# Performance work log

Measured on AMD Instinct MI355X. Metric: run time of the kernel, lower is better.

## Reference

```python
import math
import jax, jax.numpy as jnp
from jax import lax

D_MODEL = 1024
BATCH = 8
SEQ = 4096
DEPTH = 2
DEC_BATCH = 128
DEC_SEQ = 1
PAST_LEN = 16384

HEAD_DIM = 64
N_HEADS = 8
N_KV_HEADS = 2
GQA_GROUP = N_HEADS // N_KV_HEADS
ATTN_WIDTH = N_HEADS * HEAD_DIM
KV_WIDTH = N_KV_HEADS * HEAD_DIM
WINDOW = 128
BLOCK = WINDOW
POOL_SIZES = (2, 4, 8, 16)
POOL_GROUP_WIDTH = 128
POOL_WIDTH = len(POOL_SIZES) * POOL_GROUP_WIDTH
POOL_STATE = max(POOL_SIZES) - 1
MIX_WIDTH = ATTN_WIDTH + POOL_WIDTH
IN_WIDTH = ATTN_WIDTH + 2 * KV_WIDTH + POOL_WIDTH
D_FF = 2816
N_BUCKETS = 32
MAX_DISTANCE = 128
N_SUBLAYERS = 3
N_MOD = 3 * N_SUBLAYERS
EPS = 1e-6


def rms_norm(x, g):
    xf = x.astype(jnp.float32)
    y = xf * lax.rsqrt(jnp.mean(xf * xf, axis=-1, keepdims=True) + EPS)
    return (y * g.astype(jnp.float32)).astype(x.dtype)


def swiglu(h, wg, wu, wd):
    return (jax.nn.silu(h @ wg) * (h @ wu)) @ wd


def t5_bucket(dist):
    n = jnp.maximum(dist, 0)
    max_exact = N_BUCKETS // 2
    nf = jnp.maximum(n, 1).astype(jnp.float32)
    large = max_exact + (jnp.log(nf / max_exact) / math.log(MAX_DISTANCE / max_exact)
                         * (N_BUCKETS - max_exact)).astype(jnp.int32)
    large = jnp.minimum(large, N_BUCKETS - 1)
    return jnp.where(n < max_exact, n, large)


def window_attention(q, k, v, key_valid, offset, sinks, rel_bias):
    B, N, Q = q.shape[:3]
    K = k.shape[2]
    qg = q.reshape(B, N, Q, N_KV_HEADS, GQA_GROUP, HEAD_DIM)
    s = jnp.einsum("bnqkgd,bnskd->bnkgqs", qg, k,
                   preferred_element_type=jnp.float32) * (HEAD_DIM ** -0.5)
    dist = jnp.arange(Q)[:, None] + offset - jnp.arange(K)[None, :]
    bias = rel_bias[t5_bucket(dist)].astype(jnp.float32)
    bias = bias.transpose(2, 0, 1).reshape(N_KV_HEADS, GQA_GROUP, Q, K)
    valid = ((dist >= 0) & (dist <= WINDOW))[None] & key_valid[:, None, :]
    s = jnp.where(valid[None, :, None, None], s + bias, -jnp.inf)
    sink = sinks.astype(jnp.float32).reshape(N_KV_HEADS, GQA_GROUP, 1, 1)
    m = jnp.maximum(jnp.max(s, axis=-1, keepdims=True), sink)
    p = jnp.exp(s - m)
    denom = jnp.sum(p, axis=-1, keepdims=True) + jnp.exp(sink - m)
    o = jnp.einsum("bnkgqs,bnskd->bnqkgd", (p / denom).astype(v.dtype), v)
    return o.reshape(B, N, Q, ATTN_WIDTH)


def prompt_attention(q, k, v, sinks, rel_bias):
    B, S = q.shape[:2]
    nb = S // BLOCK
    qb = q.reshape(B, nb, BLOCK, N_HEADS, HEAD_DIM)
    kb = k.reshape(B, nb, BLOCK, N_KV_HEADS, HEAD_DIM)
    vb = v.reshape(B, nb, BLOCK, N_KV_HEADS, HEAD_DIM)

    def with_prev(xb):
        prev = jnp.pad(xb, ((0, 0), (1, 0), (0, 0), (0, 0), (0, 0)))[:, :-1]
        return jnp.concatenate([prev, xb], axis=2)

    key_valid = jnp.concatenate(
        [jnp.broadcast_to(jnp.arange(nb)[:, None] > 0, (nb, BLOCK)),
         jnp.ones((nb, BLOCK), dtype=bool)], axis=1)
    o = window_attention(qb, with_prev(kb), with_prev(vb), key_valid, BLOCK, sinks, rel_bias)
    return o.reshape(B, S, ATTN_WIDTH)


def multiscale_pool(u_ext, pos0, n_prev, pool_w, pool_scale):
    L = u_ext.shape[1]
    uf = u_ext.astype(jnp.float32)
    cs = jnp.cumsum(uf, axis=1)
    pos = pos0 + jnp.arange(L)
    outs = []
    for g, w in enumerate(POOL_SIZES):
        lo, hi = g * POOL_GROUP_WIDTH, (g + 1) * POOL_GROUP_WIDTH
        cg = cs[..., lo:hi]
        lagged = jnp.pad(cg, ((0, 0), (w, 0), (0, 0)))[:, :L]
        count = jnp.minimum(pos + 1, w).astype(jnp.float32)[None, :, None]
        pooled = (cg - lagged) / count - uf[..., lo:hi]
        pooled = pooled[:, n_prev:].astype(u_ext.dtype)
        outs.append(pooled @ pool_w[g])
    return jnp.concatenate(outs, axis=-1) * pool_scale


def split_projection(z):
    return jnp.split(z, [ATTN_WIDTH, ATTN_WIDTH + KV_WIDTH, ATTN_WIDTH + 2 * KV_WIDTH], axis=-1)


def run_trunk(x, c, mixer, w_ada, b_ada, norm_gain, w_in, w_out,
              ffn1_wg, ffn1_wu, ffn1_wd, ffn2_wg, ffn2_wu, ffn2_wd, final_gain):
    states = []
    for l in range(DEPTH):
        mod = (jax.nn.silu(c) @ w_ada[l] + b_ada[l]).reshape(c.shape[0], 1, N_MOD, D_MODEL)

        def modulate(h, i):
            return rms_norm(h, norm_gain[l, i]) * (1 + mod[:, :, 3 * i + 1]) + mod[:, :, 3 * i]

        def gate(i):
            return mod[:, :, 3 * i + 2]

        x = x + 0.5 * gate(0) * swiglu(modulate(x, 0), ffn1_wg[l], ffn1_wu[l], ffn1_wd[l])
        z = modulate(x, 1) @ w_in[l]
        mixed, st = mixer(l, z)
        x = x + gate(1) * (mixed @ w_out[l])
        x = x + 0.5 * gate(2) * swiglu(modulate(x, 2), ffn2_wg[l], ffn2_wu[l], ffn2_wd[l])
        states.append(st)
    return rms_norm(x, final_gain), states


def setup_inputs(seed: int = 0) -> dict:
    key = jax.random.key(seed)
    ks = jax.random.split(key, 24)
    f32 = jnp.float32
    nrm = lambda k, shape, s: jax.random.normal(k, shape, f32) * s
    return {
        "x_prompt": nrm(ks[0], (BATCH, SEQ, D_MODEL), 1.0),
        "x_sample": nrm(ks[1], (DEC_BATCH, DEC_SEQ, D_MODEL), 1.0),
        "c_prompt": nrm(ks[2], (BATCH, D_MODEL), 1.0),
        "c_sample": nrm(ks[3], (DEC_BATCH, D_MODEL), 1.0),
        "cache_k": nrm(ks[4], (DEPTH, DEC_BATCH, WINDOW, N_KV_HEADS, HEAD_DIM), 1.0),
        "cache_v": nrm(ks[5], (DEPTH, DEC_BATCH, WINDOW, N_KV_HEADS, HEAD_DIM), 1.0),
        "state_pool": nrm(ks[6], (DEPTH, DEC_BATCH, POOL_STATE, POOL_WIDTH), 1.0),
        "w_ada": nrm(ks[7], (DEPTH, D_MODEL, N_MOD * D_MODEL), D_MODEL ** -0.5),
        "b_ada": nrm(ks[8], (DEPTH, N_MOD * D_MODEL), 0.02),
        "norm_gain": 1.0 + nrm(ks[9], (DEPTH, N_SUBLAYERS, D_MODEL), 0.02),
        "w_in": nrm(ks[10], (DEPTH, D_MODEL, IN_WIDTH), D_MODEL ** -0.5),
        "w_out": nrm(ks[11], (DEPTH, MIX_WIDTH, D_MODEL), MIX_WIDTH ** -0.5),
        "sinks": nrm(ks[12], (DEPTH, N_HEADS), 1.0),
        "rel_bias": nrm(ks[13], (N_BUCKETS, N_HEADS), 0.5),
        "pool_w": nrm(ks[14], (DEPTH, len(POOL_SIZES), POOL_GROUP_WIDTH, POOL_GROUP_WIDTH),
                      POOL_GROUP_WIDTH ** -0.5),
        "pool_scale": 1.0 + nrm(ks[15], (DEPTH, POOL_WIDTH), 0.1),
        "ffn1_wg": nrm(ks[16], (DEPTH, D_MODEL, D_FF), D_MODEL ** -0.5),
        "ffn1_wu": nrm(ks[17], (DEPTH, D_MODEL, D_FF), D_MODEL ** -0.5),
        "ffn1_wd": nrm(ks[18], (DEPTH, D_FF, D_MODEL), D_FF ** -0.5),
        "ffn2_wg": nrm(ks[19], (DEPTH, D_MODEL, D_FF), D_MODEL ** -0.5),
        "ffn2_wu": nrm(ks[20], (DEPTH, D_MODEL, D_FF), D_MODEL ** -0.5),
        "ffn2_wd": nrm(ks[21], (DEPTH, D_FF, D_MODEL), D_FF ** -0.5),
        "final_gain": 1.0 + nrm(ks[22], (D_MODEL,), 0.02),
    }


def reference(x_prompt, x_sample, c_prompt, c_sample, cache_k, cache_v, state_pool,
              w_ada, b_ada, norm_gain, w_in, w_out, sinks, rel_bias, pool_w, pool_scale,
              ffn1_wg, ffn1_wu, ffn1_wd, ffn2_wg, ffn2_wu, ffn2_wd, final_gain):

    def prompt_mixer(l, z):
        B, S = z.shape[:2]
        q, k, v, u = split_projection(z)
        k = k.reshape(B, S, N_KV_HEADS, HEAD_DIM)
        v = v.reshape(B, S, N_KV_HEADS, HEAD_DIM)
        attn = prompt_attention(q.reshape(B, S, N_HEADS, HEAD_DIM), k, v, sinks[l], rel_bias)
        pool = multiscale_pool(u, 0, 0, pool_w[l], pool_scale[l])
        return (jnp.concatenate([attn, pool], axis=-1),
                (k[:, -WINDOW:], v[:, -WINDOW:], u[:, -POOL_STATE:]))

    def sample_mixer(l, z):
        B, T = z.shape[:2]
        q, k, v, u = split_projection(z)
        k_all = jnp.concatenate([cache_k[l], k.reshape(B, T, N_KV_HEADS, HEAD_DIM)], axis=1)
        v_all = jnp.concatenate([cache_v[l], v.reshape(B, T, N_KV_HEADS, HEAD_DIM)], axis=1)
        key_valid = jnp.ones((1, WINDOW + T), dtype=bool)
        attn = window_attention(q.reshape(B, 1, T, N_HEADS, HEAD_DIM), k_all[:, None],
                                v_all[:, None], key_valid, WINDOW, sinks[l], rel_bias)[:, 0]
        u_ext = jnp.concatenate([state_pool[l], u], axis=1)
        pool = multiscale_pool(u_ext, PAST_LEN - POOL_STATE, POOL_STATE, pool_w[l], pool_scale[l])
        return (jnp.concatenate([attn, pool], axis=-1),
                (k_all[:, -WINDOW:], v_all[:, -WINDOW:], u_ext[:, -POOL_STATE:]))

    y_prompt, st_p = run_trunk(x_prompt, c_prompt, prompt_mixer, w_ada, b_ada, norm_gain, w_in,
                               w_out, ffn1_wg, ffn1_wu, ffn1_wd, ffn2_wg, ffn2_wu, ffn2_wd,
                               final_gain)
    y_sample, st_s = run_trunk(x_sample, c_sample, sample_mixer, w_ada, b_ada, norm_gain, w_in,
                               w_out, ffn1_wg, ffn1_wu, ffn1_wd, ffn2_wg, ffn2_wu, ffn2_wd,
                               final_gain)
    new_k_prompt = jnp.stack([s[0] for s in st_p])
    new_v_prompt = jnp.stack([s[1] for s in st_p])
    new_pool_prompt = jnp.stack([s[2] for s in st_p])
    new_k_sample = jnp.stack([s[0] for s in st_s])
    new_v_sample = jnp.stack([s[1] for s in st_s])
    new_pool_sample = jnp.stack([s[2] for s in st_s])
    return (y_prompt, y_sample, new_k_prompt, new_v_prompt, new_pool_prompt,
            new_k_sample, new_v_sample, new_pool_sample)
```

## Files before the change

kernel.hip:

```cpp
#include <hip/hip_runtime.h>
#include <hip/hip_cooperative_groups.h>
#include <cstdio>
#include <cstdint>
namespace cg = cooperative_groups;
namespace pg8 {
#define PG8_LAS __attribute__((address_space(3)))
typedef unsigned short bf16_t;
typedef short bf16x8 __attribute__((ext_vector_type(8)));
typedef float f32x4 __attribute__((ext_vector_type(4)));
typedef unsigned u32x4 __attribute__((ext_vector_type(4)));
constexpr int BM = 256, BK = 64, HALF = 128, HTB = HALF * BK * 2  , STAGE_BYTES = 8 * HTB, NXCD = 8, WGM = 8;

__host__ __device__ __forceinline__ int lds_byte(int r, int c) { const int st = (r >> 4) * 2 + (c >> 5), rr = r & 15, cc = c & 31, ob = rr * 64 + cc * 2; return st * 1024 + (ob ^ (((ob >> 9) & 1) << 5)); }
__host__ __device__ __forceinline__ void stage_rc(int b, int& R, int& C) { const int st = b / 1024, sb = b % 1024, swz = sb ^ (((sb >> 9) & 1) << 5); R = (st >> 1) * 16 + swz / 64; C = (st & 1) * 32 + (swz % 64) / 2; }
__host__ __device__ __forceinline__ int perm32(int rho) { const int n = rho >> 4, i = rho & 15; return 8 * (i >> 2) + 4 * n + (i & 3); }

struct Unit { int pm, pn, k0; };
struct Gemm { const bf16_t* A; const bf16_t* Bt; int M, N, K; };

struct StaticOrder {
    static constexpr bool SPLIT = false;
    int nM, nN, nwg, G, c;
    __host__ __device__ void init(int M, int N, int G_, int c_, int K_ = 1024, int half_pm_ = -1) { nM = M / BM; nN = N / BM; nwg = nM * nN; G = G_; c = c_; (void)K_; (void)half_pm_; }
    __host__ __device__ bool next(int i, Unit& u) const {
// ... 107 lines not shown
            for (int b = 0; b < 2; ++b)
#pragma unroll
                for (int m = 0; m < 4; ++m)
#pragma unroll
                    for (int n = 0; n < 2; ++n) acc[a][b][m][n] = (f32x4){0.f, 0.f, 0.f, 0.f};
        cur = nxt; cA = nA; cB = nB; ++ui;
        if constexpr (ALIGN_EPI) { if (wr == 1) PG8_BAR; }
    }
    PG8_WAIT_V(0);
    if constexpr (!ALIGN_EPI) { if (wr == 0) PG8_BAR; }
    PG8_BAR;
    if constexpr (Epi::AFTER_DRAIN) { E.fused(acc, cur, wr, wc, fr, fq, lds, wid, lane); S.done(cur); }
#undef PG8_SA
#undef PG8_SB
#undef PG8_STAGE
#undef PG8_LDA
#undef PG8_LDB
#undef PG8_MMA
#undef PG8_WAIT_V
#undef PG8_WAIT_L
#undef PG8_BAR
#undef PG8_SCHED
}
}
#ifndef PG8_SP2
#define PG8_SP2 true
#endif
#ifndef PG8_ALIGN
#define PG8_ALIGN true
#endif
#ifndef N_LAUNCH_PER_PHASE
#define N_LAUNCH_PER_PHASE 0
#endif

#define DI __device__ __forceinline__
#define LAS __attribute__((address_space(3)))
typedef unsigned short bf16_t;
typedef short bf16x8 __attribute__((ext_vector_type(8)));
typedef short s16x4 __attribute__((ext_vector_type(4)));
typedef float f32x4 __attribute__((ext_vector_type(4)));
typedef float f32x2 __attribute__((ext_vector_type(2)));
typedef float f32x16 __attribute__((ext_vector_type(16)));
typedef unsigned u32x4 __attribute__((ext_vector_type(4)));
typedef unsigned u32x2 __attribute__((ext_vector_type(2)));
typedef __bf16 bf16x2_t __attribute__((ext_vector_type(2)));

constexpr int TP = 32768, TS = 128, TT = TP + TS, MPAD = 33024;
constexpr int DM = 1024, FF = 2816, INW = 1280, NMOD = 9216, MODLD = 2 * NMOD;
constexpr int SEQ = 4096;
constexpr float EPS = 1e-6f, LOG2E = 1.4426950408889634f, C2 = 0.125f * 1.4426950408889634f;
constexpr int TBLD = 132;
constexpr size_t O_Y = 0, O_KP = 33685504, O_VP = 33947648, O_PP = 34209792, O_KS = 34332672, O_VS = 38526976, O_PS = 42721280, O_END = 44687360;
constexpr size_t MiB = 1u << 20;
constexpr size_t WS_BAR = 65536, WS_BAR_BYTES = 16384;
constexpr size_t WS_TB = 0, WS_CS = 1 * MiB, WS_MOD = 2 * MiB, WS_WADA = 12 * MiB, WS_L0 = 48 * MiB, LAYER_BYTES = 38 * MiB;
constexpr size_t LW_GU1 = 0, LW_D1 = 11 * MiB, LW_IN = 16 * MiB + MiB / 2, LW_OUT = 19 * MiB, LW_GU2 = 21 * MiB, LW_D2 = 32 * MiB, LW_POOL = 37 * MiB + MiB / 2;
constexpr size_t WS_X = 124 * MiB, WS_H = 253 * MiB, WS_ACT = 318 * MiB, WS_Z = WS_ACT, WS_MIX = WS_ACT + 96 * MiB, WS_END = 496 * MiB;
static_assert(WS_X + (size_t)MPAD * DM * 4 <= WS_H && WS_H + (size_t)MPAD * DM * 2 <= WS_ACT && WS_ACT + (size_t)MPAD * FF * 2 <= WS_END, "ws map");
static_assert(WS_Z + (size_t)MPAD * INW * 2 <= WS_MIX && WS_MIX + (size_t)MPAD * DM * 2 <= WS_END, "ws map 2");
static_assert(WS_MOD + (size_t)136 * MODLD * 4 <= WS_WADA && WS_WADA + (size_t)MODLD * DM * 2 <= WS_L0 && WS_L0 + 2 * LAYER_BYTES <= WS_X, "ws map 3");
constexpr int LDS_BYTES = 147456;
constexpr int NPH = 23;

struct Params { const float* in[23]; float* out; unsigned char* ws; int ph_lo, ph_hi; };

DI float bf2f(bf16_t b) { return __uint_as_float((unsigned)b << 16); }
DI unsigned pk2(float lo, float hi) { f32x2 v = {lo, hi}; bf16x2_t b = __builtin_convertvector(v, bf16x2_t); return __builtin_bit_cast(unsigned, b); }
DI float wave_sum(float v) {
#pragma unroll
    for (int o = 1; o < 64; o <<= 1) v += __shfl_xor(v, o);
    return v;
}
DI float wave_max(float v) {
#pragma unroll
    for (int o = 1; o < 64; o <<= 1) v = fmaxf(v, __shfl_xor(v, o));
    return v;
}
DI int crow(int r, int hi) { return (r & 3) + 8 * (r >> 2) + 4 * hi; }
DI f32x4 bf4_to_f4(const bf16_t* p) { const u32x2 v = *(const u32x2*)p; return (f32x4){__uint_as_float(v.x << 16), __uint_as_float(v.x & 0xffff0000u), __uint_as_float(v.y << 16), __uint_as_float(v.y & 0xffff0000u)}; }
#define MFMA32(a, b, c) __builtin_amdgcn_mfma_f32_32x32x16_bf16((a), (b), (c), 0, 0, 0)

struct EpiStoreBf16 {
    static constexpr bool PERM = true, AFTER_DRAIN = false;
    bf16_t* O; int ldc;
    DI void operator()(const pg8::f32x4 (&acc)[2][2][4][2], const pg8::Unit& u, int wr, int wc, int fr, int fq) const {
        const int row0 = u.pm * 256 + wr * 64 + fr, col0 = u.pn * 256 + wc * 32 + 8 * fq;
#pragma unroll
        for (int ai = 0; ai < 2; ++ai)
#pragma unroll
            for (int m = 0; m < 4; ++m) { bf16_t* rowp = O + (size_t)(row0 + ai * 128 + m * 16) * ldc + col0;
#pragma unroll
                for (int bj = 0; bj < 2; ++bj) { const f32x4 v0 = acc[ai][bj][m][0], v1 = acc[ai][bj][m][1];
                    u32x4 w; w.x = pk2(v0[0], v0[1]); w.y = pk2(v0[2], v0[3]); w.z = pk2(v1[0], v1[1]); w.w = pk2(v1[2], v1[3]);
                    *(u32x4*)(rowp + bj * 128) = w; } }
    }
};
DI float silu_mul(float g, float u) { return g * u * __builtin_amdgcn_rcpf(1.0f + __builtin_amdgcn_exp2f(-g * LOG2E)); }
struct EpiSwiGLU {
    static constexpr bool PERM = true, AFTER_DRAIN = false;
    bf16_t* O;
    DI void operator()(const pg8::f32x4 (&acc)[2][2][4][2], const pg8::Unit& u, int wr, int wc, int fr, int fq) const {
        const int row0 = u.pm * 256 + wr * 64 + fr, col0 = u.pn * 128 + wc * 32 + 8 * fq;
#pragma unroll
        for (int ai = 0; ai < 2; ++ai)
#pragma unroll
            for (int m = 0; m < 4; ++m) { bf16_t* rowp = O + (size_t)(row0 + ai * 128 + m * 16) * FF + col0;
                const f32x4 g0 = acc[ai][0][m][0], g1 = acc[ai][0][m][1], u0 = acc[ai][1][m][0], u1 = acc[ai][1][m][1];
                u32x4 w; w.x = pk2(silu_mul(g0[0], u0[0]), silu_mul(g0[1], u0[1])); w.y = pk2(silu_mul(g0[2], u0[2]), silu_mul(g0[3], u0[3]));
                w.z = pk2(silu_mul(g1[0], u1[0]), silu_mul(g1[1], u1[1])); w.w = pk2(silu_mul(g1[2], u1[2]), silu_mul(g1[3], u1[3]));
                *(u32x4*)rowp = w; }
    }
};
struct SplitOrder {
    static constexpr bool SPLIT = true;
    pg8::StaticOrder base; int nmain, nN, nchunk, G, c;
    DI void init(int N, int K, int G_, int c_) { base.init(TP, N, G_, c_, K, -1); nN = N / 256; nmain = (TP / 256) * nN; nchunk = K / 256; G = G_; c = c_; }
    DI bool next(int i, pg8::Unit& u) const {
        const int L = i * G + c;
        if (L < nmain) return base.next(i, u);
        const int s = L - nmain; if (s >= nN * nchunk) return false;
        u.pm = TP / 256; u.pn = s % nN; u.k0 = (s / nN) * 4; return true;
    }
    DI void a_ready(const pg8::Unit&) const {}
    DI void done(const pg8::Unit&) const {}
};
struct EpiResid {
    static constexpr bool PERM = false, AFTER_DRAIN = false;
    const float* xin_p; const float* xin_s; float* X; const float* gate; float coef;
    DI void operator()(const pg8::f32x4 (&acc)[2][2][4][2], const pg8::Unit& u, int wr, int wc, int fr, int fq) const {
        const int row0 = u.pm * 256 + wr * 64 + fr, col0 = u.pn * 256 + wc * 32 + 4 * fq;
        if (u.pm == TP / 256) {
#pragma unroll
            for (int m = 0; m < 4; ++m) { const int row = row0 + m * 16; const float* gp = gate + (size_t)(8 + row - TP) * MODLD; float* dst = X + (size_t)row * DM;
#pragma unroll
                for (int bj = 0; bj < 2; ++bj)
#pragma unroll
                    for (int n = 0; n < 2; ++n) { const int col = col0 + bj * 128 + n * 16; const f32x4 gv = *(const f32x4*)(gp + col); const f32x4 v = (gv * coef) * acc[0][bj][m][n];
                        unsafeAtomicAdd(dst + col + 0, v[0]); unsafeAtomicAdd(dst + col + 1, v[1]); unsafeAtomicAdd(dst + col + 2, v[2]); unsafeAtomicAdd(dst + col + 3, v[3]); } }
            return;
        }
#pragma unroll
        for (int ai = 0; ai < 2; ++ai)
#pragma unroll
            for (int m = 0; m < 4; ++m) { const int row = row0 + ai * 128 + m * 16; const int rr = row < TT ? row : TT - 1;
                const float* src = rr < TP ? xin_p + (size_t)rr * DM : xin_s + (size_t)(rr - TP) * DM;
                const int gb = rr < TP ? (rr >> 12) : 8 + rr - TP;
                const float* gp = gate + (size_t)gb * MODLD; float* dst = X + (size_t)row * DM;
#pragma unroll
                for (int bj = 0; bj < 2; ++bj)
#pragma unroll
                    for (int n = 0; n < 2; ++n) { const int col = col0 + bj * 128 + n * 16;
                        const f32x4 xv = *(const f32x4*)(src + col), gv = *(const f32x4*)(gp + col);
                        *(f32x4*)(dst + col) = xv + (gv * coef) * acc[ai][bj][m][n]; } }
    }
};
struct EpiMod {
    static constexpr bool PERM = false, AFTER_DRAIN = false;
    float* mod; const float* bias;
    DI void operator()(const pg8::f32x4 (&acc)[2][2][4][2], const pg8::Unit& u, int wr, int wc, int fr, int fq) const {
        const int row0 = u.pm * 256 + wr * 64 + fr, col0 = u.pn * 256 + wc * 32 + 4 * fq;
#pragma unroll
        for (int ai = 0; ai < 2; ++ai)
#pragma unroll
            for (int m = 0; m < 4; ++m) { const int row = row0 + ai * 128 + m * 16;
                if (row < 136) {
#pragma unroll
                    for (int bj = 0; bj < 2; ++bj)
#pragma unroll
                        for (int n = 0; n < 2; ++n) { const int col = col0 + bj * 128 + n * 16;
                            *(f32x4*)(mod + (size_t)row * MODLD + col) = acc[ai][bj][m][n] + *(const f32x4*)(bias + col); } } }
    }
};
typedef const __attribute__((address_space(4))) Params* KP;
DI void transpose_item(const float* W, int K, int N, bf16_t* WT, int mode, LAS float* scr, int item, int lane) {
    const int nblk = N / 32, kb = item / nblk, nb = item % nblk, k0 = 64 * kb, n0 = 32 * nb;
#pragma unroll 8
    for (int i = 0; i < 32; ++i) { const int kk = 2 * i + (lane >> 5); scr[kk * 33 + (lane & 31)] = W[(size_t)(k0 + kk) * N + n0 + (lane & 31)]; }
    asm volatile("s_waitcnt lgkmcnt(0)" ::: "memory");
    int rbase = n0;
    if (mode == 1) rbase = (n0 >> 7) * 256 + (n0 & 127);
    if (mode == 2) rbase = (n0 >> 7) * 256 + 128 + (n0 & 127);
    const int c = lane & 7;
#pragma unroll
    for (int j = 0; j < 4; ++j) { const int n = (lane >> 3) + 8 * j; const LAS float* s = scr + (8 * c) * 33 + n;
        u32x4 o; o.x = pk2(s[0 * 33], s[1 * 33]); o.y = pk2(s[2 * 33], s[3 * 33]); o.z = pk2(s[4 * 33], s[5 * 33]); o.w = pk2(s[6 * 33], s[7 * 33]);
        *(u32x4*)(WT + (size_t)(rbase + n) * K + k0 + 8 * c) = o; }
    asm volatile("s_waitcnt lgkmcnt(0)" ::: "memory");
}
constexpr int I_ADA = (DM / 64) * (NMOD / 32), I_FU = (DM / 64) * (FF / 32), I_FD = (FF / 64) * (DM / 32), I_IN = (DM / 64) * (INW / 32), I_OUT = (DM / 64) * (DM / 32), I_POOL = 4 * 8;
constexpr int IPL = I_ADA + 4 * I_FU + 2 * I_FD + I_IN + I_OUT + I_POOL;
DI int t5_bucket(int n) {
    if (n < 16) return n;
    int b = 16;
    b += (n >= 19); b += (n >= 21); b += (n >= 24); b += (n >= 27); b += (n >= 31); b += (n >= 35); b += (n >= 40); b += (n >= 46);
    b += (n >= 52); b += (n >= 59); b += (n >= 67); b += (n >= 77); b += (n >= 87); b += (n >= 99); b += (n >= 113);
    return b;
}
DI void prologue(KP P, LAS unsigned char* lds, int gw, int NGW, int gtid, int GT, int wid, int lane) {
    LAS float* scr = (LAS float*)(lds + wid * 8448);
    for (int it = gw; it < 2 * IPL; it += NGW) {
        const int l = it / IPL; int r = it - l * IPL;
        unsigned char* wl = P->ws + WS_L0 + (size_t)l * LAYER_BYTES;
        const float* src; bf16_t* dst; int K, N, mode = 0;
        if (r < I_ADA) { src = P->in[7] + (size_t)l * DM * NMOD; K = DM; N = NMOD; dst = (bf16_t*)(P->ws + WS_WADA) + (size_t)l * NMOD * DM; }
        else if ((r -= I_ADA) < I_FU) { src = P->in[16] + (size_t)l * DM * FF; K = DM; N = FF; dst = (bf16_t*)(wl + LW_GU1); mode = 1; }
        else if ((r -= I_FU) < I_FU) { src = P->in[17] + (size_t)l * DM * FF; K = DM; N = FF; dst = (bf16_t*)(wl + LW_GU1); mode = 2; }
        else if ((r -= I_FU) < I_FD) { src = P->in[18] + (size_t)l * FF * DM; K = FF; N = DM; dst = (bf16_t*)(wl + LW_D1); }
        else if ((r -= I_FD) < I_IN) { src = P->in[10] + (size_t)l * DM * INW; K = DM; N = INW; dst = (bf16_t*)(wl + LW_IN); }
        else if ((r -= I_IN) < I_OUT) { src = P->in[11] + (size_t)l * DM * DM; K = DM; N = DM; dst = (bf16_t*)(wl + LW_OUT); }
        else if ((r -= I_OUT) < I_FU) { src = P->in[19] + (size_t)l * DM * FF; K = DM; N = FF; dst = (bf16_t*)(wl + LW_GU2); mode = 1; }
        else if ((r -= I_FU) < I_FU) { src = P->in[20] + (size_t)l * DM * FF; K = DM; N = FF; dst = (bf16_t*)(wl + LW_GU2); mode = 2; }
        else if ((r -= I_FU) < I_FD) { src = P->in[21] + (size_t)l * FF * DM; K = FF; N = DM; dst = (bf16_t*)(wl + LW_D2); }
        else { r -= I_FD; const int g = r >> 3; r &= 7; src = P->in[14] + (size_t)(l * 4 + g) * 16384; K = 128; N = 128; dst = (bf16_t*)(wl + LW_POOL) + (size_t)g * 16384; }
        transpose_item(src, K, N, dst, mode, scr, r, lane);
    }
    bf16_t* CS = (bf16_t*)(P->ws + WS_CS);
    for (int idx = gtid; idx < 256 * DM; idx += GT) {
        const int row = idx >> 10; float v = 0.f;
        if (row < 8) v = P->in[2][idx]; else if (row < 136) v = P->in[3][idx - 8 * DM];
        const float s = v / (1.0f + __expf(-v));
        CS[idx] = (bf16_t)(pk2(row < 136 ? s : 0.f, 0.f) & 0xffffu);
    }
    float* TB = (float*)(P->ws + WS_TB);
    for (int idx = gtid; idx < 8 * TBLD; idx += GT) { const int h = idx / TBLD, d = idx % TBLD; const int dd = d < 128 ? d : 128;
        TB[idx] = P->in[13][t5_bucket(dd) * 8 + h] * LOG2E; }
}

template <bool FINAL>
DI void norm_phase(const float* xp, const float* xs, const float* gain, const float* modsh, bf16_t* H, float* Y, int gw, int NGW, int lane, float* xcopy = nullptr) {
    for (int blk = gw; blk < TT / 16; blk += NGW) {
        const int row0 = blk * 16; const bool prompt = row0 < TP;
        f32x4 Gv[4], Sv[4];
        if (FINAL) {
#pragma unroll
            for (int j = 0; j < 4; ++j) { Gv[j] = ((const f32x4*)gain)[lane + 64 * j]; Sv[j] = (f32x4){0.f, 0.f, 0.f, 0.f}; }
        } else if (prompt) {
            const float* mp = modsh + (size_t)(row0 >> 12) * MODLD;
#pragma unroll
            for (int j = 0; j < 4; ++j) { Gv[j] = ((const f32x4*)gain)[lane + 64 * j] * (((const f32x4*)(mp + DM))[lane + 64 * j] + 1.0f); Sv[j] = ((const f32x4*)mp)[lane + 64 * j]; }
        }
#pragma unroll 1
        for (int r4 = 0; r4 < 16; r4 += 4) {
            f32x4 v[4][4]; float ss[4];
#pragma unroll
            for (int q = 0; q < 4; ++q) { const int row = row0 + r4 + q;
                const float* xr = row < TP ? xp + (size_t)row * DM : xs + (size_t)(row - TP) * DM;
#pragma unroll
                for (int j = 0; j < 4; ++j) v[q][j] = ((const f32x4*)xr)[lane + 64 * j]; }
#pragma unroll
            for (int q = 0; q < 4; ++q) { float a = 0.f;
#pragma unroll
                for (int j = 0; j < 4; ++j) a += (v[q][j].x * v[q][j].x + v[q][j].y * v[q][j].y) + (v[q][j].z * v[q][j].z + v[q][j].w * v[q][j].w);
                ss[q] = a; }
#pragma unroll
            for (int o = 1; o < 64; o <<= 1) {
#pragma unroll
                for (int q = 0; q < 4; ++q) ss[q] += __shfl_xor(ss[q], o); }
#pragma unroll
            for (int q = 0; q < 4; ++q) { const int row = row0 + r4 + q;
                if (!FINAL && !prompt) {
                    const float* mp = modsh + (size_t)(8 + row - TP) * MODLD;
#pragma unroll
                    for (int j = 0; j < 4; ++j) { Gv[j] = ((const f32x4*)gain)[lane + 64 * j] * (((const f32x4*)(mp + DM))[lane + 64 * j] + 1.0f); Sv[j] = ((const f32x4*)mp)[lane + 64 * j]; }
                    if (xcopy) {
#pragma unroll
                        for (int j = 0; j < 4; ++j) ((f32x4*)(xcopy + (size_t)row * DM))[lane + 64 * j] = v[q][j]; }
                }
                const float rstd = 1.0f / sqrtf(ss[q] * (1.0f / DM) + EPS);
                if (FINAL) {
#pragma unroll
                    for (int j = 0; j < 4; ++j) ((f32x4*)(Y + (size_t)row * DM))[lane + 64 * j] = v[q][j] * rstd * Gv[j];
                } else {
#pragma unroll
                    for (int j = 0; j < 4; ++j) { const f32x4 h = v[q][j] * rstd * Gv[j] + Sv[j]; u32x2 w; w.x = pk2(h.x, h.y); w.y = pk2(h.z, h.w);
                        ((u32x2*)(H + (size_t)row * DM))[lane + 64 * j] = w; }
                }
            }
        }
    }
}

constexpr int KS_LD = 72, VT_LD = 264;
constexpr int ATT_KS = 0, ATT_VT = 256 * KS_LD * 2, ATT_TB = ATT_VT + 64 * VT_LD * 2;
DI void attn_unit(LAS unsigned char* lds, const bf16_t* Z, bf16_t* MIX, const float* TB, const float* sinks_l, int b, int n, int kvh, int tid) {
    const int lane = tid & 63, wid = tid >> 6, r = lane & 31, hh = lane >> 5;
    LAS bf16_t* Ks = (LAS bf16_t*)(lds + ATT_KS); LAS bf16_t* Vt = (LAS bf16_t*)(lds + ATT_VT); LAS float* tb = (LAS float*)(lds + ATT_TB);
    const int base = b * SEQ + n * 128;
#pragma unroll
    for (int i = 0; i < 4; ++i) {
        const int c = tid + 512 * i, key = c >> 3, part = c & 7;
        u32x4 kv = {0u, 0u, 0u, 0u}, vv = {0u, 0u, 0u, 0u};
        if (n > 0 || key >= 128) { const bf16_t* zr = Z + (size_t)(base - 128 + key) * INW + kvh * 64 + part * 8; kv = *(const u32x4*)(zr + 512); vv = *(const u32x4*)(zr + 640); }
        *(LAS u32x4*)(Ks + key * KS_LD + part * 8) = kv;
        LAS bf16_t* vd = Vt + (part * 8) * VT_LD + key;
        vd[0 * VT_LD] = (bf16_t)(vv.x & 0xffffu); vd[1 * VT_LD] = (bf16_t)(vv.x >> 16); vd[2 * VT_LD] = (bf16_t)(vv.y & 0xffffu); vd[3 * VT_LD] = (bf16_t)(vv.y >> 16);
        vd[4 * VT_LD] = (bf16_t)(vv.z & 0xffffu); vd[5 * VT_LD] = (bf16_t)(vv.z >> 16); vd[6 * VT_LD] = (bf16_t)(vv.w & 0xffffu); vd[7 * VT_LD] = (bf16_t)(vv.w >> 16);
    }
    for (int i = tid; i < 4 * TBLD; i += 512) tb[i] = TB[kvh * 4 * TBLD + i];
    const int hl = wid >> 1, h = kvh * 4 + hl;
    const float sink2 = sinks_l[h] * LOG2E;
    LAS const float* tbh = tb + hl * TBLD;
    bf16x8 qf[4];
    {   const bf16_t* qrow = Z + (size_t)(base + (wid & 1) * 64 + r) * INW + h * 64 + 8 * hh;
#pragma unroll
        for (int c = 0; c < 4; ++c) qf[c] = *(const bf16x8*)(qrow + 16 * c); }
    __syncthreads();
#pragma unroll 1
    for (int sub = 0; sub < 2; ++sub) {
        const int qoff = (wid & 1) * 64 + sub * 32, kt0 = qoff >> 5, q = qoff + r;
        f32x16 sc[5];
#pragma unroll
        for (int t = 0; t < 5; ++t) {
#pragma unroll
            for (int i = 0; i < 16; ++i) sc[t][i] = 0.f;
#pragma unroll
            for (int c = 0; c < 4; ++c) { const bf16x8 a = *(LAS const bf16x8*)(Ks + (32 * (kt0 + t) + r) * KS_LD + 16 * c + 8 * hh); sc[t] = MFMA32(a, qf[c], sc[t]); }
        }
        if (sub == 0) {
            const bf16_t* qrow = Z + (size_t)(base + q + 32) * INW + h * 64 + 8 * hh;
#pragma unroll
            for (int c = 0; c < 4; ++c) qf[c] = *(const bf16x8*)(qrow + 16 * c);
        }
        float m = -INFINITY;
        const int rel = r - 4 * hh;
#pragma unroll
        for (int t = 0; t < 5; ++t) {
            const bool dead = (n == 0) && (kt0 + t < 4);
#pragma unroll
// ... 240 lines not shown
            if (og + 1u == (tg + 1u) * nx) xb_add(&bar[XB_TOPGEN], 1u);
            else XB_SPIN(xb_ld(&bar[XB_TOPGEN]) == tg, bar);
            __builtin_amdgcn_fence(__ATOMIC_ACQUIRE, "agent");
            xb_add(&bar[XB_XGEN(b.x)], 1u);
            asm volatile("s_waitcnt vmcnt(0)" ::: "memory");
        } else {
            XB_SPIN(xb_ld(&bar[XB_XGEN(b.x)]) == gen, bar);
            __builtin_amdgcn_fence(__ATOMIC_ACQUIRE, "agent");
            asm volatile("s_waitcnt vmcnt(0)" ::: "memory");
        }
    }
    __syncthreads();
}
DI KP kargs() { unsigned long long v = (unsigned long long)__builtin_amdgcn_kernarg_segment_ptr(); asm volatile("" : "+s"(v)); return (KP)v; }
#define PH_VARS KP Pk = kargs(); int tid = threadIdx.x; asm volatile("" : "+v"(tid)); const int lane = tid & 63, wid = __builtin_amdgcn_readfirstlane(tid >> 6); \
    const int G = gridDim.x, bx = blockIdx.x; const int gw = bx * 8 + wid, NGW = G * 8, gtid = bx * 512 + tid, GT = G * 512; unsigned char* ws = Pk->ws; (void)lane; (void)gw; (void)NGW; (void)gtid; (void)GT; (void)ws;
__global__ void __launch_bounds__(512, 2) fwd(Params Pdummy) {
    extern __shared__ __attribute__((aligned(16))) unsigned char lds_g[];
    LAS unsigned char* lds = (LAS unsigned char*)lds_g;
    cg::grid_group grid = cg::this_grid();
    int lo, hi; unsigned* barw; { KP Pk = kargs(); lo = Pk->ph_lo; hi = Pk->ph_hi; barw = (unsigned*)(Pk->ws + WS_BAR); }
    if (hi > 1000) grid.sync();
    if (threadIdx.x < 2) ((volatile LAS unsigned*)(lds + 131072))[threadIdx.x] = 0u;
    __syncthreads();
    XcdBarrier xb; xb.bar = barw; xb.x = 0; xb.st = nullptr;
    if (hi - lo > 1) xb = xcd_barrier_post(barw, (volatile LAS unsigned*)(lds + 131072));
#ifndef PROBE_REP
#define PROBE_REP -1
#endif
#ifndef PROBE_N
#define PROBE_N 0
#endif
#ifndef PROBE_MIX
#define PROBE_MIX 0
#endif
#ifndef PROBE_SYNC
#define PROBE_SYNC 0
#endif
#define REPS(k) for (int rep_ = 0; rep_ < ((k) == PROBE_REP ? 1 + PROBE_N : 1); ++rep_)
#define IN(k) (lo <= (k) && (k) < hi)
#define SEAM(k) do { if (IN(k) && IN((k) + 1)) xcd_barrier(xb); } while (0)
    if (IN(0)) REPS(0) { PH_VARS prologue(Pk, lds, gw, NGW, gtid, GT, wid, lane); }
    SEAM(0);
    for (int i_ = 0; i_ < PROBE_SYNC; ++i_) xcd_barrier(xb);
    if (IN(1)) REPS(1) { PH_VARS
        pg8::Gemm g{(const bf16_t*)(ws + WS_CS), (const bf16_t*)(ws + WS_WADA), 256, MODLD, DM}; pg8::StaticOrder S; S.init(256, MODLD, G, bx);
        EpiMod E{(float*)(ws + WS_MOD), Pk->in[8]};
        pg8::gemm_phase<EpiMod, pg8::StaticOrder, PG8_ALIGN, PG8_SP2>(lds, g, S, E, tid);
    }
    SEAM(1);
#pragma unroll 1
    for (int l = 0; l < 2; ++l) {
        const int pb = 2 + 10 * l;
#define LAYER_VARS unsigned char* wl = ws + WS_L0 + (size_t)l * LAYER_BYTES; float* X = (float*)(ws + WS_X); bf16_t* H = (bf16_t*)(ws + WS_H); bf16_t* ACT = (bf16_t*)(ws + WS_ACT); bf16_t* Z = (bf16_t*)(ws + WS_Z); bf16_t* MIX = (bf16_t*)(ws + WS_MIX); \
        const float* modl = (const float*)(ws + WS_MOD) + (size_t)l * NMOD; const float* gain_l = Pk->in[9] + (size_t)l * 3 * DM; \
        (void)wl; (void)X; (void)H; (void)ACT; (void)Z; (void)MIX; (void)modl; (void)gain_l;
        if (IN(pb + 0)) REPS(pb + 0) { PH_VARS LAYER_VARS
            const float* xin_p = l == 0 ? Pk->in[0] : X; const float* xin_s = l == 0 ? Pk->in[1] : X + (size_t)TP * DM;
            norm_phase<false>(xin_p, xin_s, gain_l, modl, H, nullptr, gw, NGW, lane, l == 0 ? X : nullptr); }
        SEAM(pb + 0);
        if (IN(pb + 1)) REPS(pb + 1) { PH_VARS LAYER_VARS
            pg8::Gemm g{H, (const bf16_t*)(wl + LW_GU1), MPAD, 2 * FF, DM}; pg8::StaticOrder S; S.init(MPAD, 2 * FF, G, bx, DM, TP / 256);
            EpiSwiGLU E{ACT};
            pg8::gemm_phase<EpiSwiGLU, pg8::StaticOrder, PG8_ALIGN, PG8_SP2>(lds, g, S, E, tid);
        }
        SEAM(pb + 1);
        if (IN(pb + 2)) REPS(pb + 2) { PH_VARS LAYER_VARS
            const float* xin_p = l == 0 ? Pk->in[0] : X; const float* xin_s = l == 0 ? Pk->in[1] : X + (size_t)TP * DM;
            pg8::Gemm g{ACT, (const bf16_t*)(wl + LW_D1), MPAD, DM, FF}; SplitOrder S; S.init(DM, FF, G, bx);
            EpiResid E{xin_p, xin_s, X, modl + 2 * DM, 0.5f};
            pg8::gemm_phase<EpiResid, SplitOrder, PG8_ALIGN, PG8_SP2>(lds, g, S, E, tid);
#ifdef PROBE_FD
            if (l == 0) { pg8::StaticOrder S2; S2.init(TP, DM, G, bx); pg8::gemm_phase<EpiResid, pg8::StaticOrder, PG8_ALIGN, PG8_SP2>(lds, g, S2, E, tid); }
#endif
        }
        SEAM(pb + 2);
        if (IN(pb + 3)) REPS(pb + 3) { PH_VARS LAYER_VARS norm_phase<false>(X, X + (size_t)TP * DM, gain_l + DM, modl + 3 * DM, H, nullptr, gw, NGW, lane); }
        SEAM(pb + 3);
        if (IN(pb + 4)) REPS(pb + 4) { PH_VARS LAYER_VARS
            pg8::Gemm g{H, (const bf16_t*)(wl + LW_IN), MPAD, INW, DM}; pg8::StaticOrder S; S.init(MPAD, INW, G, bx, DM, TP / 256);
            EpiStoreBf16 E{Z, INW};
            pg8::gemm_phase<EpiStoreBf16, pg8::StaticOrder, PG8_ALIGN, PG8_SP2>(lds, g, S, E, tid);
        }
        SEAM(pb + 4);
        if (IN(pb + 5)) REPS(pb + 5) { PH_VARS LAYER_VARS
            const float* TB = (const float*)(ws + WS_TB);
            const float* sinks_l = Pk->in[12] + l * 8;
            const float* ck = Pk->in[4] + (size_t)l * 128 * 128 * 128; const float* cv = Pk->in[5] + (size_t)l * 128 * 128 * 128; const float* sp = Pk->in[6] + (size_t)l * 128 * 15 * 512;
            for (int id = bx; id < 816; id += G) {
                if (id < 512) { for (int rp = 0; rp < (PROBE_MIX == 1 ? 2 : 1); ++rp) { const int kvh = id & 1, bn = id >> 1; attn_unit(lds, Z, MIX, TB, sinks_l, bn >> 5, bn & 31, kvh, tid); } }
                else if (id < 784) { for (int rp = 0; rp < (PROBE_MIX == 2 ? 2 : 1); ++rp) pool_unit(lds, Z, sp, (const bf16_t*)(wl + LW_POOL), Pk->in[15] + l * 512, MIX, id - 512, tid); }
                else { for (int rp = 0; rp < (PROBE_MIX == 3 ? 2 : 1); ++rp) { const int task = (id - 784) * 8 + wid; sattn_task((LAS float*)(lds + wid * 4096), Z, ck, cv, MIX, TB, sinks_l, task >> 1, task & 1, lane); __syncthreads(); } }
            }
            for (int rp = 0; rp < (PROBE_MIX == 4 ? 2 : 1); ++rp) states_copy(Pk, Z, l, gtid, GT);
        }
        SEAM(pb + 5);
        if (IN(pb + 6)) REPS(pb + 6) { PH_VARS LAYER_VARS
            pg8::Gemm g{MIX, (const bf16_t*)(wl + LW_OUT), MPAD, DM, DM}; SplitOrder S; S.init(DM, DM, G, bx);
            EpiResid E{X, X + (size_t)TP * DM, X, modl + 5 * DM, 1.0f};
            pg8::gemm_phase<EpiResid, SplitOrder, PG8_ALIGN, PG8_SP2>(lds, g, S, E, tid);
        }
        SEAM(pb + 6);
        if (IN(pb + 7)) REPS(pb + 7) { PH_VARS LAYER_VARS norm_phase<false>(X, X + (size_t)TP * DM, gain_l + 2 * DM, modl + 6 * DM, H, nullptr, gw, NGW, lane); }
        SEAM(pb + 7);
        if (IN(pb + 8)) REPS(pb + 8) { PH_VARS LAYER_VARS
            pg8::Gemm g{H, (const bf16_t*)(wl + LW_GU2), MPAD, 2 * FF, DM}; pg8::StaticOrder S; S.init(MPAD, 2 * FF, G, bx, DM, TP / 256);
            EpiSwiGLU E{ACT};
            pg8::gemm_phase<EpiSwiGLU, pg8::StaticOrder, PG8_ALIGN, PG8_SP2>(lds, g, S, E, tid);
        }
        SEAM(pb + 8);
        if (IN(pb + 9)) REPS(pb + 9) { PH_VARS LAYER_VARS
            pg8::Gemm g{ACT, (const bf16_t*)(wl + LW_D2), MPAD, DM, FF}; SplitOrder S; S.init(DM, FF, G, bx);
            EpiResid E{X, X + (size_t)TP * DM, X, modl + 8 * DM, 0.5f};
            pg8::gemm_phase<EpiResid, SplitOrder, PG8_ALIGN, PG8_SP2>(lds, g, S, E, tid);
        }
        SEAM(pb + 9);
    }
    if (IN(22)) REPS(22) { PH_VARS float* X = (float*)(ws + WS_X); norm_phase<true>(X, X + (size_t)TP * DM, Pk->in[22], nullptr, nullptr, Pk->out, gw, NGW, lane); }
#undef IN
#undef SEAM
}

extern "C" void kernel_launch(void* const* d_in, const int* in_sizes, int n_in, void* d_out, int out_size, void* d_ws, size_t ws_size, hipStream_t stream) {
    static int grid = 0;
    if (grid == 0) {
        if (n_in != 23 || (size_t)out_size != O_END || ws_size < WS_END) { fprintf(stderr, "kernel_launch: unexpected sizes n_in %d out %d ws %zu\n", n_in, out_size, ws_size); grid = -1; return; }
        int dev = 0, cus = 0, per_cu = 0;
        (void)hipGetDevice(&dev); (void)hipDeviceGetAttribute(&cus, hipDeviceAttributeMultiprocessorCount, dev);
        if (hipFuncSetAttribute((const void*)fwd, hipFuncAttributeMaxDynamicSharedMemorySize, LDS_BYTES) != hipSuccess) { fprintf(stderr, "kernel_launch: hipFuncSetAttribute failed\n"); grid = -1; return; }
        if (hipOccupancyMaxActiveBlocksPerMultiprocessor(&per_cu, (const void*)fwd, 512, LDS_BYTES) != hipSuccess || per_cu < 1) { fprintf(stderr, "kernel_launch: occupancy query says %d\n", per_cu); per_cu = 1; }
        (void)hipGetLastError();
        grid = cus * per_cu;
    }
    if (grid < 0) return;
    Params p{};
    for (int i = 0; i < 23; ++i) p.in[i] = (const float*)d_in[i];
    p.out = (float*)d_out; p.ws = (unsigned char*)d_ws;
#if N_LAUNCH_PER_PHASE
    for (int ph = 0; ph < NPH; ++ph) { p.ph_lo = ph; p.ph_hi = ph + 1; hipLaunchKernelGGL(fwd, dim3(grid), dim3(512), LDS_BYTES, stream, p); }
#else
    p.ph_lo = 0; p.ph_hi = NPH;
    if (hipMemsetAsync((char*)d_ws + WS_BAR, 0, WS_BAR_BYTES, stream) != hipSuccess) { fprintf(stderr, "kernel_launch: memset failed\n"); return; }
    void* args[] = {&p};
    hipError_t e = hipLaunchCooperativeKernel((const void*)fwd, dim3(grid), dim3(512), args, LDS_BYTES, stream);
    if (e != hipSuccess) fprintf(stderr, "kernel_launch: cooperative launch failed: %s (grid %d)\n", hipGetErrorString(e), grid);
#endif
}
```

Measured before the change: 3.517 ms.

## Store prompt residual stream in bf16 and move sample rows to separate fp32 buffer

```diff
diff --git a/kernel.hip b/kernel.hip
--- a/kernel.hip
+++ b/kernel.hip
@@ -183,6 +183,7 @@
 constexpr int TBLD = 132;
 constexpr size_t O_Y = 0, O_KP = 33685504, O_VP = 33947648, O_PP = 34209792, O_KS = 34332672, O_VS = 38526976, O_PS = 42721280, O_END = 44687360;
 constexpr size_t MiB = 1u << 20;
+constexpr size_t WS_XS = 1 * (1u << 20) + 512 * 1024;
 constexpr size_t WS_BAR = 65536, WS_BAR_BYTES = 16384;
 constexpr size_t WS_TB = 0, WS_CS = 1 * MiB, WS_MOD = 2 * MiB, WS_WADA = 12 * MiB, WS_L0 = 48 * MiB, LAYER_BYTES = 38 * MiB;
 constexpr size_t LW_GU1 = 0, LW_D1 = 11 * MiB, LW_IN = 16 * MiB + MiB / 2, LW_OUT = 19 * MiB, LW_GU2 = 21 * MiB, LW_D2 = 32 * MiB, LW_POOL = 37 * MiB + MiB / 2;
@@ -256,33 +257,57 @@
     DI void done(const pg8::Unit&) const {}
 };
 struct EpiResid {
-    static constexpr bool PERM = false, AFTER_DRAIN = false;
-    const float* xin_p; const float* xin_s; float* X; const float* gate; float coef;
+    static constexpr bool PERM = true, AFTER_DRAIN = false;
+    const float* xin_f32; bf16_t* XB; float* XSv; const float* gate; float coef;
     DI void operator()(const pg8::f32x4 (&acc)[2][2][4][2], const pg8::Unit& u, int wr, int wc, int fr, int fq) const {
-        const int row0 = u.pm * 256 + wr * 64 + fr, col0 = u.pn * 256 + wc * 32 + 4 * fq;
+        const int row0 = u.pm * 256 + wr * 64 + fr, col0 = u.pn * 256 + wc * 32 + 8 * fq;
         if (u.pm == TP / 256) {
 #pragma unroll
-            for (int m = 0; m < 4; ++m) { const int row = row0 + m * 16; const float* gp = gate + (size_t)(8 + row - TP) * MODLD; float* dst = X + (size_t)row * DM;
+            for (int m = 0; m < 4; ++m) { const int row = row0 + m * 16; const float* gp = gate + (size_t)(8 + row - TP) * MODLD; float* dst = XSv + (size_t)row * DM;
 #pragma unroll
                 for (int bj = 0; bj < 2; ++bj)
 #pragma unroll
-                    for (int n = 0; n < 2; ++n) { const int col = col0 + bj * 128 + n * 16; const f32x4 gv = *(const f32x4*)(gp + col); const f32x4 v = (gv * coef) * acc[0][bj][m][n];
+                    for (int n = 0; n < 2; ++n) { const int col = col0 + bj * 128 + n * 4; const f32x4 gv = *(const f32x4*)(gp + col); const f32x4 v = (gv * coef) * acc[0][bj][m][n];
                         unsafeAtomicAdd(dst + col + 0, v[0]); unsafeAtomicAdd(dst + col + 1, v[1]); unsafeAtomicAdd(dst + col + 2, v[2]); unsafeAtomicAdd(dst + col + 3, v[3]); } }
             return;
         }
-#pragma unroll
-        for (int ai = 0; ai < 2; ++ai)
-#pragma unroll
-            for (int m = 0; m < 4; ++m) { const int row = row0 + ai * 128 + m * 16; const int rr = row < TT ? row : TT - 1;
-                const float* src = rr < TP ? xin_p + (size_t)rr * DM : xin_s + (size_t)(rr - TP) * DM;
-                const int gb = rr < TP ? (rr >> 12) : 8 + rr - TP;
-                const float* gp = gate + (size_t)gb * MODLD; float* dst = X + (size_t)row * DM;
-#pragma unroll
-                for (int bj = 0; bj < 2; ++bj)
-#pragma unroll
-                    for (int n = 0; n < 2; ++n) { const int col = col0 + bj * 128 + n * 16;
-                        const f32x4 xv = *(const f32x4*)(src + col), gv = *(const f32x4*)(gp + col);
-                        *(f32x4*)(dst + col) = xv + (gv * coef) * acc[ai][bj][m][n]; } }
+        const float* gp = gate + (size_t)(u.pm >> 4) * MODLD;
+        f32x4 gv[2][2];
+#pragma unroll
+        for (int bj = 0; bj < 2; ++bj)
+#pragma unroll
+            for (int n = 0; n < 2; ++n) gv[bj][n] = *(const f32x4*)(gp + col0 + bj * 128 + n * 4) * coef;
+        if (xin_f32) {
+#pragma unroll
+            for (int ai = 0; ai < 2; ++ai)
+#pragma unroll
+                for (int m = 0; m < 4; ++m) { const size_t ro = (size_t)(row0 + ai * 128 + m * 16) * DM + col0;
+#pragma unroll
+                    for (int bj = 0; bj < 2; ++bj) { const f32x4 x0 = *(const f32x4*)(xin_f32 + ro + bj * 128), x1 = *(const f32x4*)(xin_f32 + ro + bj * 128 + 4);
+                        const f32x4 o0 = x0 + gv[bj][0] * acc[ai][bj][m][0], o1 = x1 + gv[bj][1] * acc[ai][bj][m][1];
+                        u32x4 w; w.x = pk2(o0[0], o0[1]); w.y = pk2(o0[2], o0[3]); w.z = pk2(o1[0], o1[1]); w.w = pk2(o1[2], o1[3]);
+                        *(u32x4*)(XB + ro + bj * 128) = w; } }
+        } else {
+#pragma unroll
+            for (int ai = 0; ai < 2; ++ai) {
+                u32x4 xr[4][2];
+#pragma unroll
+                for (int m = 0; m < 4; ++m)
+#pragma unroll
+                    for (int bj = 0; bj < 2; ++bj) xr[m][bj] = *(const u32x4*)(XB + (size_t)(row0 + ai * 128 + m * 16) * DM + col0 + bj * 128);
+                asm volatile("" ::: "memory");
+#pragma unroll
+                for (int m = 0; m < 4; ++m)
+#pragma unroll
+                    for (int bj = 0; bj < 2; ++bj) { const u32x4 r = xr[m][bj];
+                        const f32x4 x0 = {__uint_as_float(r.x << 16), __uint_as_float(r.x & 0xffff0000u), __uint_as_float(r.y << 16), __uint_as_float(r.y & 0xffff0000u)};
+                        const f32x4 x1 = {__uint_as_float(r.z << 16), __uint_as_float(r.z & 0xffff0000u), __uint_as_float(r.w << 16), __uint_as_float(r.w & 0xffff0000u)};
+                        const f32x4 o0 = x0 + gv[bj][0] * acc[ai][bj][m][0], o1 = x1 + gv[bj][1] * acc[ai][bj][m][1];
+                        u32x4 w; w.x = pk2(o0[0], o0[1]); w.y = pk2(o0[2], o0[3]); w.z = pk2(o1[0], o1[1]); w.w = pk2(o1[2], o1[3]);
+                        *(u32x4*)(XB + (size_t)(row0 + ai * 128 + m * 16) * DM + col0 + bj * 128) = w; }
+                asm volatile("" ::: "memory");
+            }
+        }
     }
 };
 struct EpiMod {
@@ -358,8 +383,8 @@
 }
 
 template <bool FINAL>
-DI void norm_phase(const float* xp, const float* xs, const float* gain, const float* modsh, bf16_t* H, float* Y, int gw, int NGW, int lane, float* xcopy = nullptr) {
-    for (int blk = gw; blk < TT / 16; blk += NGW) {
+DI void norm_phase(const float* xp, const float* xs, const float* gain, const float* modsh, bf16_t* H, float* Y, int gw, int NGW, int lane, float* xcopy = nullptr, int blk_lo = 0) {
+    for (int blk = blk_lo + gw; blk < TT / 16; blk += NGW) {
         const int row0 = blk * 16; const bool prompt = row0 < TP;
         f32x4 Gv[4], Sv[4];
         if (FINAL) {
@@ -405,6 +430,53 @@
 #pragma unroll
                     for (int j = 0; j < 4; ++j) { const f32x4 h = v[q][j] * rstd * Gv[j] + Sv[j]; u32x2 w; w.x = pk2(h.x, h.y); w.y = pk2(h.z, h.w);
                         ((u32x2*)(H + (size_t)row * DM))[lane + 64 * j] = w; }
+                }
+            }
+        }
+    }
+}
+
+template <bool FINAL>
+DI void norm_phase_bf(const bf16_t* XB, const float* gain, const float* modsh, bf16_t* H, float* Y, int gw, int NGW, int lane) {
+    for (int blk = gw; blk < TP / 16; blk += NGW) {
+        const int row0 = blk * 16;
+        f32x4 Gv[2][2], Sv[2][2];
+        const float* mp = FINAL ? nullptr : modsh + (size_t)(row0 >> 12) * MODLD;
+#pragma unroll
+        for (int j = 0; j < 2; ++j)
+#pragma unroll
+            for (int h = 0; h < 2; ++h) { const int fi = 2 * lane + 128 * j + h;
+                if (FINAL) { Gv[j][h] = ((const f32x4*)gain)[fi]; Sv[j][h] = (f32x4){0.f, 0.f, 0.f, 0.f}; }
+                else { Gv[j][h] = ((const f32x4*)gain)[fi] * (((const f32x4*)(mp + DM))[fi] + 1.0f); Sv[j][h] = ((const f32x4*)mp)[fi]; } }
+#pragma unroll 1
+        for (int r8 = 0; r8 < 16; r8 += 8) {
+            u32x4 raw[8][2]; float ss[8];
+#pragma unroll
+            for (int q = 0; q < 8; ++q)
+#pragma unroll
+                for (int j = 0; j < 2; ++j) raw[q][j] = *(const u32x4*)(XB + (size_t)(row0 + r8 + q) * DM + 8 * lane + 512 * j);
+#pragma unroll
+            for (int q = 0; q < 8; ++q) { float a = 0.f;
+#pragma unroll
+                for (int j = 0; j < 2; ++j)
+#pragma unroll
+                    for (int e = 0; e < 4; ++e) { const float lo = __uint_as_float(raw[q][j][e] << 16), hi = __uint_as_float(raw[q][j][e] & 0xffff0000u); a += lo * lo + hi * hi; }
+                ss[q] = a; }
+#pragma unroll
+            for (int o = 1; o < 64; o <<= 1) {
+#pragma unroll
+                for (int q = 0; q < 8; ++q) ss[q] += __shfl_xor(ss[q], o); }
+#pragma unroll
+            for (int q = 0; q < 8; ++q) { const int row = row0 + r8 + q;
+                const float rstd = 1.0f / sqrtf(ss[q] * (1.0f / DM) + EPS);
+#pragma unroll
+                for (int j = 0; j < 2; ++j) { const u32x4 r = raw[q][j];
+                    const f32x4 x0 = {__uint_as_float(r.x << 16), __uint_as_float(r.x & 0xffff0000u), __uint_as_float(r.y << 16), __uint_as_float(r.y & 0xffff0000u)};
+                    const f32x4 x1 = {__uint_as_float(r.z << 16), __uint_as_float(r.z & 0xffff0000u), __uint_as_float(r.w << 16), __uint_as_float(r.w & 0xffff0000u)};
+                    const f32x4 h0 = x0 * rstd * Gv[j][0] + Sv[j][0], h1 = x1 * rstd * Gv[j][1] + Sv[j][1];
+                    if (FINAL) { float* yp = Y + (size_t)row * DM + 8 * lane + 512 * j; *(f32x4*)yp = h0; *(f32x4*)(yp + 4) = h1; }
+                    else { u32x4 w; w.x = pk2(h0[0], h0[1]); w.y = pk2(h0[2], h0[3]); w.z = pk2(h1[0], h1[1]); w.w = pk2(h1[2], h1[3]);
+                        *(u32x4*)(H + (size_t)row * DM + 8 * lane + 512 * j) = w; }
                 }
             }
         }
@@ -751,12 +823,12 @@
 #pragma unroll 1
     for (int l = 0; l < 2; ++l) {
         const int pb = 2 + 10 * l;
-#define LAYER_VARS unsigned char* wl = ws + WS_L0 + (size_t)l * LAYER_BYTES; float* X = (float*)(ws + WS_X); bf16_t* H = (bf16_t*)(ws + WS_H); bf16_t* ACT = (bf16_t*)(ws + WS_ACT); bf16_t* Z = (bf16_t*)(ws + WS_Z); bf16_t* MIX = (bf16_t*)(ws + WS_MIX); \
+#define LAYER_VARS unsigned char* wl = ws + WS_L0 + (size_t)l * LAYER_BYTES; bf16_t* XB = (bf16_t*)(ws + WS_X); float* XS = (float*)(ws + WS_XS); float* XSv = XS - (size_t)TP * DM; bf16_t* H = (bf16_t*)(ws + WS_H); bf16_t* ACT = (bf16_t*)(ws + WS_ACT); bf16_t* Z = (bf16_t*)(ws + WS_Z); bf16_t* MIX = (bf16_t*)(ws + WS_MIX); \
         const float* modl = (const float*)(ws + WS_MOD) + (size_t)l * NMOD; const float* gain_l = Pk->in[9] + (size_t)l * 3 * DM; \
-        (void)wl; (void)X; (void)H; (void)ACT; (void)Z; (void)MIX; (void)modl; (void)gain_l;
+        (void)wl; (void)XB; (void)XS; (void)XSv; (void)H; (void)ACT; (void)Z; (void)MIX; (void)modl; (void)gain_l;
         if (IN(pb + 0)) REPS(pb + 0) { PH_VARS LAYER_VARS
-            const float* xin_p = l == 0 ? Pk->in[0] : X; const float* xin_s = l == 0 ? Pk->in[1] : X + (size_t)TP * DM;
-            norm_phase<false>(xin_p, xin_s, gain_l, modl, H, nullptr, gw, NGW, lane, l == 0 ? X : nullptr); }
+            if (l == 0) norm_phase<false>(Pk->in[0], Pk->in[1], gain_l, modl, H, nullptr, gw, NGW, lane, XSv);
+            else { norm_phase_bf<false>(XB, gain_l, modl, H, nullptr, gw, NGW, lane); norm_phase<false>(nullptr, XS, gain_l, modl, H, nullptr, gw, NGW, lane, nullptr, TP / 16); } }
         SEAM(pb + 0);
         if (IN(pb + 1)) REPS(pb + 1) { PH_VARS LAYER_VARS
             pg8::Gemm g{H, (const bf16_t*)(wl + LW_GU1), MPAD, 2 * FF, DM}; pg8::StaticOrder S; S.init(MPAD, 2 * FF, G, bx, DM, TP / 256);
@@ -765,16 +837,12 @@
         }
         SEAM(pb + 1);
         if (IN(pb + 2)) REPS(pb + 2) { PH_VARS LAYER_VARS
-            const float* xin_p = l == 0 ? Pk->in[0] : X; const float* xin_s = l == 0 ? Pk->in[1] : X + (size_t)TP * DM;
             pg8::Gemm g{ACT, (const bf16_t*)(wl + LW_D1), MPAD, DM, FF}; SplitOrder S; S.init(DM, FF, G, bx);
-            EpiResid E{xin_p, xin_s, X, modl + 2 * DM, 0.5f};
+            EpiResid E{l == 0 ? Pk->in[0] : nullptr, XB, XSv, modl + 2 * DM, 0.5f};
             pg8::gemm_phase<EpiResid, SplitOrder, PG8_ALIGN, PG8_SP2>(lds, g, S, E, tid);
-#ifdef PROBE_FD
-            if (l == 0) { pg8::StaticOrder S2; S2.init(TP, DM, G, bx); pg8::gemm_phase<EpiResid, pg8::StaticOrder, PG8_ALIGN, PG8_SP2>(lds, g, S2, E, tid); }
-#endif
         }
         SEAM(pb + 2);
-        if (IN(pb + 3)) REPS(pb + 3) { PH_VARS LAYER_VARS norm_phase<false>(X, X + (size_t)TP * DM, gain_l + DM, modl + 3 * DM, H, nullptr, gw, NGW, lane); }
+        if (IN(pb + 3)) REPS(pb + 3) { PH_VARS LAYER_VARS norm_phase_bf<false>(XB, gain_l + DM, modl + 3 * DM, H, nullptr, gw, NGW, lane); norm_phase<false>(nullptr, XS, gain_l + DM, modl + 3 * DM, H, nullptr, gw, NGW, lane, nullptr, TP / 16); }
         SEAM(pb + 3);
         if (IN(pb + 4)) REPS(pb + 4) { PH_VARS LAYER_VARS
             pg8::Gemm g{H, (const bf16_t*)(wl + LW_IN), MPAD, INW, DM}; pg8::StaticOrder S; S.init(MPAD, INW, G, bx, DM, TP / 256);
@@ -796,11 +864,11 @@
         SEAM(pb + 5);
         if (IN(pb + 6)) REPS(pb + 6) { PH_VARS LAYER_VARS
             pg8::Gemm g{MIX, (const bf16_t*)(wl + LW_OUT), MPAD, DM, DM}; SplitOrder S; S.init(DM, DM, G, bx);
-            EpiResid E{X, X + (size_t)TP * DM, X, modl + 5 * DM, 1.0f};
+            EpiResid E{nullptr, XB, XSv, modl + 5 * DM, 1.0f};
             pg8::gemm_phase<EpiResid, SplitOrder, PG8_ALIGN, PG8_SP2>(lds, g, S, E, tid);
         }
         SEAM(pb + 6);
-        if (IN(pb + 7)) REPS(pb + 7) { PH_VARS LAYER_VARS norm_phase<false>(X, X + (size_t)TP * DM, gain_l + 2 * DM, modl + 6 * DM, H, nullptr, gw, NGW, lane); }
+        if (IN(pb + 7)) REPS(pb + 7) { PH_VARS LAYER_VARS norm_phase_bf<false>(XB, gain_l + 2 * DM, modl + 6 * DM, H, nullptr, gw, NGW, lane); norm_phase<false>(nullptr, XS, gain_l + 2 * DM, modl + 6 * DM, H, nullptr, gw, NGW, lane, nullptr, TP / 16); }
         SEAM(pb + 7);
         if (IN(pb + 8)) REPS(pb + 8) { PH_VARS LAYER_VARS
             pg8::Gemm g{H, (const bf16_t*)(wl + LW_GU2), MPAD, 2 * FF, DM}; pg8::StaticOrder S; S.init(MPAD, 2 * FF, G, bx, DM, TP / 256);
@@ -810,12 +878,12 @@
         SEAM(pb + 8);
         if (IN(pb + 9)) REPS(pb + 9) { PH_VARS LAYER_VARS
             pg8::Gemm g{ACT, (const bf16_t*)(wl + LW_D2), MPAD, DM, FF}; SplitOrder S; S.init(DM, FF, G, bx);
-            EpiResid E{X, X + (size_t)TP * DM, X, modl + 8 * DM, 0.5f};
+            EpiResid E{nullptr, XB, XSv, modl + 8 * DM, 0.5f};
             pg8::gemm_phase<EpiResid, SplitOrder, PG8_ALIGN, PG8_SP2>(lds, g, S, E, tid);
         }
         SEAM(pb + 9);
     }
-    if (IN(22)) REPS(22) { PH_VARS float* X = (float*)(ws + WS_X); norm_phase<true>(X, X + (size_t)TP * DM, Pk->in[22], nullptr, nullptr, Pk->out, gw, NGW, lane); }
+    if (IN(22)) REPS(22) { PH_VARS norm_phase_bf<true>((const bf16_t*)(ws + WS_X), Pk->in[22], nullptr, nullptr, Pk->out, gw, NGW, lane); norm_phase<true>(nullptr, (const float*)(ws + WS_XS), Pk->in[22], nullptr, nullptr, Pk->out, gw, NGW, lane, nullptr, TP / 16); }
 #undef IN
 #undef SEAM
 }
```

New measurement: 3.410 ms. 1.03x faster.
